# Optimization experiments

Measured on AMD Instinct MI355X. Metric: run time of the kernel, lower is better.

Reference implementation:

```python
import jax, jax.numpy as jnp
from jax import lax

D_MODEL = 1024
BATCH = 4
SEQ = 4096
DEPTH = 4

GRID_W = 64
CTX_LEN = 256
N_BRANCH = 3
BRANCH_WIDTH = D_MODEL // 2
RET_HEADS = 4
RET_HEAD_DIM = BRANCH_WIDTH // RET_HEADS
RET_WIDTH = RET_HEADS * RET_HEAD_DIM
RET_CHUNK = 128
LRU_WIDTH = BRANCH_WIDTH
LRU_BLOCKS = 8
LRU_BLOCK = LRU_WIDTH // LRU_BLOCKS
LRU_CONV = 4
LRU_CONV_PAD_LEFT = 1
LRU_C = 8.0
ATT_HEAD_DIM = 64
ATT_Q_HEADS = BRANCH_WIDTH // ATT_HEAD_DIM
ATT_KV_HEADS = 2
ATT_GROUP = ATT_Q_HEADS // ATT_KV_HEADS
ATT_WIDTH = ATT_Q_HEADS * ATT_HEAD_DIM
ATT_KV_WIDTH = ATT_KV_HEADS * ATT_HEAD_DIM
Q_BLOCK = 128
ROPE_THETA = 10000.0
D_FF = 256 * ((8 * D_MODEL // 3 + 255) // 256)
MACARON_WEIGHT = 0.5
N_SUB = 3
NORM_EPS = 1e-6
IN_SIZES = (RET_WIDTH, RET_WIDTH, RET_WIDTH, RET_WIDTH, LRU_WIDTH, LRU_WIDTH,
            ATT_WIDTH, ATT_KV_WIDTH, ATT_KV_WIDTH, N_BRANCH * D_MODEL)
D_IN = sum(IN_SIZES)


def _rms(x, g):
    xf = x.astype(jnp.float32)
    y = xf * lax.rsqrt(jnp.mean(xf * xf, axis=-1, keepdims=True) + NORM_EPS)
    return (y * g.astype(jnp.float32)).astype(x.dtype)


def _modulate(x, g, shift, scale):
    return _rms(x, g) * (1 + scale) + shift


def _swiglu(h, w_in, w_out):
    a, b = jnp.split(h @ w_in, 2, axis=-1)
    return (jax.nn.silu(a) * b) @ w_out


def _half_ffn(s, m, g, w_in, w_out):
    return MACARON_WEIGHT * m[:, 2] * _swiglu(_modulate(s, g, m[:, 0], m[:, 1]), w_in, w_out)


def _split_cols(z):
    offs = []
    acc = 0
    for s in IN_SIZES[:-1]:
        acc += s
        offs.append(acc)
    return jnp.split(z, offs, axis=-1)


def _heads(t, n_heads):
    return t.reshape(*t.shape[:-1], n_heads, t.shape[-1] // n_heads)


def _flip(t):
    return jnp.flip(t, axis=1)


def _same(t):
    return t


def _rope_half(x, ang):
    x1, x2 = jnp.split(x, 2, axis=-1)
    cos = jnp.cos(ang)[None, :, None, :].astype(x.dtype)
    sin = jnp.sin(ang)[None, :, None, :].astype(x.dtype)
    return jnp.concatenate([x1 * cos - x2 * sin, x1 * sin + x2 * cos], axis=-1)


def _axial_rope(x, rows, cols):
    half = x.shape[-1] // 2
    freqs = ROPE_THETA ** (-jnp.arange(0, half, 2, dtype=jnp.float32) / half)
    xr, xc = jnp.split(x, 2, axis=-1)
    return jnp.concatenate([_rope_half(xr, rows[:, None] * freqs[None]),
                            _rope_half(xc, cols[:, None] * freqs[None])], axis=-1)


def _retention_chunks(q, k, v, log_gamma, s0):
    B, L, H, _ = q.shape
    dv = v.shape[-1]
    n = L // RET_CHUNK
    pos = jnp.arange(RET_CHUNK, dtype=jnp.float32)
    diff = pos[:, None] - pos[None, :]
    lg = log_gamma.astype(jnp.float32)
    intra = jnp.where(diff[None] >= 0,
                      jnp.exp(jnp.maximum(diff, 0.0)[None] * lg[:, None, None]), 0.0).astype(q.dtype)
    q_decay = jnp.exp((pos[:, None] + 1.0) * lg[None]).astype(q.dtype)
    k_decay = jnp.exp((RET_CHUNK - 1.0 - pos)[:, None] * lg[None]).astype(q.dtype)
    s_decay = jnp.exp(RET_CHUNK * lg).astype(q.dtype)

    def to_chunks(t):
        return t.reshape(B, n, RET_CHUNK, *t.shape[2:]).swapaxes(0, 1)

    def step(s, blk):
        qc, kc, vc = blk
        scores = jnp.einsum('bihd,bjhd->bhij', qc, kc) * intra
        inner = jnp.einsum('bhij,bjhe->bihe', scores, vc)
        cross = jnp.einsum('bihd,bhde->bihe', qc, s) * q_decay[None, :, :, None]
        s_new = s * s_decay[None, :, None, None] + jnp.einsum(
            'bjhd,bjhe->bhde', kc * k_decay[None, :, :, None], vc)
        return s_new, inner + cross

    s_fin, out = lax.scan(step, s0, (to_chunks(q), to_chunks(k), to_chunks(v)))
    return out.swapaxes(0, 1).reshape(B, L, H, dv), s_fin


def _bidir_retention(qc, kc, vc, ql, kl, vl, log_gamma):
    s0 = jnp.zeros((ql.shape[0], RET_HEADS, RET_HEAD_DIM, RET_HEAD_DIM), ql.dtype)
    outs_c, outs_l = [], []
    for d in range(2):
        f = _flip if d else _same
        oc, sc = _retention_chunks(f(qc), f(kc), f(vc), log_gamma[d], s0)
        ol, _ = _retention_chunks(f(ql), f(kl), f(vl), log_gamma[d], sc)
        outs_c.append(f(oc))
        outs_l.append(f(ol))
    return outs_c[0] + outs_c[1], outs_l[0] + outs_l[1]


def _head_norm(y, g):
    yf = y.astype(jnp.float32)
    mu = jnp.mean(yf, axis=-1, keepdims=True)
    var = jnp.mean(jnp.square(yf - mu), axis=-1, keepdims=True)
    yn = ((yf - mu) * lax.rsqrt(var + NORM_EPS)).reshape(*y.shape[:2], -1)
    return (yn * g.astype(jnp.float32)).astype(y.dtype)


def _conv_centred(x, w, b):
    L = x.shape[1]
    xp = jnp.pad(x, ((0, 0), (LRU_CONV_PAD_LEFT, LRU_CONV - 1 - LRU_CONV_PAD_LEFT), (0, 0)))
    y = b
    for j in range(LRU_CONV):
        y = y + xp[:, j:j + L] * w[j]
    return y


def _block_diag(x, w, b):
    B, L, _ = x.shape
    y = jnp.einsum('blnc,ncd->blnd', x.reshape(B, L, LRU_BLOCKS, LRU_BLOCK), w)
    return y.reshape(B, L, LRU_WIDTH) + b


def _rglru_scan(x, w_a, b_a, w_x, b_x, lam, h0):
    r = jax.nn.sigmoid(_block_diag(x, w_a, b_a))
    i = jax.nn.sigmoid(_block_diag(x, w_x, b_x))
    log_a = (-LRU_C * r * jax.nn.softplus(-lam)).astype(jnp.float32)
    a = jnp.exp(log_a)
    u = jnp.sqrt(-jnp.expm1(2.0 * log_a)) * (i * x).astype(jnp.float32)

    def combine(p, q):
        a1, b1 = p
        a2, b2 = q
        return a1 * a2, a2 * b1 + b2

    a_cum, b_cum = lax.associative_scan(combine, (a, u), axis=1)
    h = b_cum + a_cum * h0[:, None]
    return h, h[:, -1]


def _bidir_rglru(xc, xl, w_a, b_a, w_x, b_x, lam):
    h0 = jnp.zeros((xl.shape[0], LRU_WIDTH), jnp.float32)
    outs_c, outs_l = [], []
    for d in range(2):
        f = _flip if d else _same
        hc, sc = _rglru_scan(f(xc), w_a[d], b_a[d], w_x[d], b_x[d], lam[d], h0)
        hl, _ = _rglru_scan(f(xl), w_a[d], b_a[d], w_x[d], b_x[d], lam[d], sc)
        outs_c.append(f(hc))
        outs_l.append(f(hl))
    return (outs_c[0] + outs_c[1]).astype(xc.dtype), (outs_l[0] + outs_l[1]).astype(xl.dtype)


def _attend(q, k, v):
    s = jnp.einsum('bqkgd,bskd->bkgqs', q, k).astype(jnp.float32) * (ATT_HEAD_DIM ** -0.5)
    p = jax.nn.softmax(s, axis=-1).astype(v.dtype)
    return jnp.einsum('bkgqs,bskd->bqkgd', p, v)


def _attend_blocks(q, k, v):
    B, T = q.shape[:2]
    nb = T // Q_BLOCK
    qb = q.reshape(B, nb, Q_BLOCK, ATT_KV_HEADS, ATT_GROUP, ATT_HEAD_DIM).swapaxes(0, 1)
    out = lax.map(lambda blk: _attend(blk, k, v), qb)
    return out.swapaxes(0, 1).reshape(B, T, ATT_WIDTH)


def _merge(y_ret, y_lru, y_att, gate_logits, w_branch, w_out):
    y = jnp.stack([y_ret, y_lru, y_att], axis=2)
    u = jnp.einsum('blnw,nwd->blnd', y, w_branch)
    g = jax.nn.sigmoid(gate_logits.reshape(*gate_logits.shape[:2], N_BRANCH, D_MODEL))
    return jnp.sum(g * u, axis=2) @ w_out


def _token_mix(hc, hl, p, rows, cols, ctx_out):
    rq_c, rk_c, rv_c, rg_c, lx_c, lz_c, aq_c, ak_c, av_c, gt_c = _split_cols(hc @ p['w_in'])
    rq_l, rk_l, rv_l, rg_l, lx_l, lz_l, aq_l, ak_l, av_l, gt_l = _split_cols(hl @ p['w_in'])
    k_scale = RET_HEAD_DIM ** -0.5
    ret_c, ret_l = _bidir_retention(
        _heads(rq_c, RET_HEADS), _heads(rk_c, RET_HEADS) * k_scale, _heads(rv_c, RET_HEADS),
        _axial_rope(_heads(rq_l, RET_HEADS), rows, cols),
        _axial_rope(_heads(rk_l, RET_HEADS) * k_scale, rows, cols),
        _heads(rv_l, RET_HEADS),
        jax.nn.log_sigmoid(p['ret_decay_logit']))
    lru_c, lru_l = _bidir_rglru(
        _conv_centred(lx_c, p['lru_conv_w'], p['lru_conv_b']),
        _conv_centred(lx_l, p['lru_conv_w'], p['lru_conv_b']),
        p['lru_w_a'], p['lru_b_a'], p['lru_w_x'], p['lru_b_x'], p['lru_lambda'])
    qc = _rms(_heads(aq_c, ATT_Q_HEADS), p['q_norm_g'])
    kc = _rms(_heads(ak_c, ATT_KV_HEADS), p['k_norm_g'])
    vc = _heads(av_c, ATT_KV_HEADS)
    ql = _axial_rope(_rms(_heads(aq_l, ATT_Q_HEADS), p['q_norm_g']), rows, cols)
    kl = _axial_rope(_rms(_heads(ak_l, ATT_KV_HEADS), p['k_norm_g']), rows, cols)
    vl = _heads(av_l, ATT_KV_HEADS)
    att_l = _attend_blocks(ql, jnp.concatenate([kc, kl], axis=1), jnp.concatenate([vc, vl], axis=1))
    y_l = _merge(_head_norm(ret_l, p['ret_norm_g']) * jax.nn.silu(rg_l),
                 jax.nn.gelu(lz_l) * lru_l, att_l, gt_l, p['w_branch'], p['w_out'])
    if not ctx_out:
        return y_l, None
    B, Lc = hc.shape[:2]
    att_c = _attend(qc.reshape(B, Lc, ATT_KV_HEADS, ATT_GROUP, ATT_HEAD_DIM), kc, vc).reshape(B, Lc, ATT_WIDTH)
    y_c = _merge(_head_norm(ret_c, p['ret_norm_g']) * jax.nn.silu(rg_c),
                 jax.nn.gelu(lz_c) * lru_c, att_c, gt_c, p['w_branch'], p['w_out'])
    return y_l, y_c


def setup_inputs(seed: int = 0) -> dict:
    key = jax.random.key(seed)
    ks = jax.random.split(key, 24)
    f32 = jnp.float32
    D = D_MODEL

    def nrm(k, shape, scale):
        return jax.random.normal(k, shape, f32) * scale

    gamma = 1.0 - 2.0 ** (-5.0 - jnp.arange(RET_HEADS, dtype=f32))
    ret_logit0 = jnp.log(gamma) - jnp.log1p(-gamma)
    u = jax.random.uniform(ks[12], (DEPTH, 2, LRU_WIDTH), f32, 0.9, 0.999)
    a0 = u ** (1.0 / LRU_C)
    lam = jnp.log(a0) - jnp.log1p(-a0)
    return {
        'x': nrm(ks[0], (BATCH, SEQ, D), 1.0),
        'c': nrm(ks[1], (BATCH, D), 1.0),
        'ctx': nrm(ks[2], (BATCH, CTX_LEN, D), 1.0),
        'c_ctx': nrm(ks[3], (D,), 1.0),
        'w_mod': nrm(ks[4], (DEPTH, D, N_SUB * 3 * D), 0.5 * D ** -0.5),
        'b_mod': nrm(ks[5], (DEPTH, N_SUB * 3 * D), 0.02),
        'norm_g': 1.0 + nrm(ks[6], (DEPTH, N_SUB, D), 0.02),
# ... rest of the reference not shown
```

## Files before the change

### kernel.hip

```cpp
#include <hip/hip_runtime.h>
#include <hip/hip_cooperative_groups.h>
#include <hip/hip_bf16.h>
#include <cstdio>
#include <cstdint>
#include <cmath>
namespace cg = cooperative_groups;
namespace pg8 {
#define PG8_LAS __attribute__((address_space(3)))
typedef unsigned short bf16_t;
typedef short bf16x8 __attribute__((ext_vector_type(8)));
typedef float f32x4 __attribute__((ext_vector_type(4)));
typedef unsigned u32x4 __attribute__((ext_vector_type(4)));
constexpr int BM = 256, BK = 64, HALF = 128, HTB = HALF * BK * 2  , STAGE_BYTES = 8 * HTB, NXCD = 8, WGM = 4;

__host__ __device__ __forceinline__ int lds_byte(int r, int c) { const int st = (r >> 4) * 2 + (c >> 5), rr = r & 15, cc = c & 31, ob = rr * 64 + cc * 2; return st * 1024 + (ob ^ (((ob >> 9) & 1) << 5)); }
__host__ __device__ __forceinline__ void stage_rc(int b, int& R, int& C) { const int st = b / 1024, sb = b % 1024, swz = sb ^ (((sb >> 9) & 1) << 5); R = (st >> 1) * 16 + swz / 64; C = (st & 1) * 32 + (swz % 64) / 2; }
__host__ __device__ __forceinline__ int perm32(int rho) { const int n = rho >> 4, i = rho & 15; return 8 * (i >> 2) + 4 * n + (i & 3); }

struct Unit { int pm, pn, k0, nk; };
struct Gemm { const bf16_t* A; const bf16_t* Bt; int M, N, K; };

struct StaticOrder {
    int nM, nN, nwg, G, c;
    __host__ __device__ void init(int M, int N, int G_, int c_) { nM = M / BM; nN = N / BM; nwg = nM * nN; G = G_; c = c_; }
// ... 816 lines not shown
    for (int it = 0; it < 2; ++it) { const int task = tid + 512 * it; const int j = task & 127, pr = task >> 7; const int c = (pr & 3) + (pr >> 2) * 8;
        const bf16* p = Z + (size_t)(r0 + j) * DIN + zc + h * 128;
        float a[8], bq[8]; unpack8(*(const v4u*)(p + 8 * c), a); unpack8(*(const v4u*)(p + 8 * (c + 4)), bq);
        float sc = scl; if (decmode == 1) sc *= __expf(lgdec * (float)(127 - j)); else if (decmode == 2) sc *= __expf(lgdec * (float)j);
        if (ROPE && lat) { const int t = t0 + j; const int pos = (c < 8) ? (t >> 6) : (t & 63);
#pragma unroll
            for (int e = 0; e < 8; ++e) { const int fi = (c & 3) * 8 + e; const float cs = ra[(pos * 32 + fi) * 2], sn = ra[(pos * 32 + fi) * 2 + 1];
                const float x1 = a[e], x2 = bq[e]; a[e] = x1 * cs - x2 * sn; bq[e] = x1 * sn + x2 * cs; } }
        if (TRANSPOSED) {
#pragma unroll
            for (int e = 0; e < 8; ++e) { dst[(8 * c + e) * RLDP + j] = (bf16)f2bf(a[e] * sc); dst[(8 * (c + 4) + e) * RLDP + j] = (bf16)f2bf(bq[e] * sc); }
        } else {
            v4u w; w.x = pk2(a[0] * sc, a[1] * sc); w.y = pk2(a[2] * sc, a[3] * sc); w.z = pk2(a[4] * sc, a[5] * sc); w.w = pk2(a[6] * sc, a[7] * sc);
            *(LAS v4u*)(dst + j * RLDP + 8 * c) = w;
            w.x = pk2(bq[0] * sc, bq[1] * sc); w.y = pk2(bq[2] * sc, bq[3] * sc); w.z = pk2(bq[4] * sc, bq[5] * sc); w.w = pk2(bq[6] * sc, bq[7] * sc);
            *(LAS v4u*)(dst + j * RLDP + 8 * (c + 4)) = w;
        } }
}
__device__ __forceinline__ void wave_mm(f32x4 (&acc)[8], const LAS bf16* Am, int row0, const LAS bf16* Bm, int lane) {
    const int r = lane & 15, g = lane >> 4;
#pragma unroll
    for (int ks = 0; ks < 4; ++ks) { const bf16x8 a = *(const LAS bf16x8*)(Am + (row0 + r) * RLDP + ks * 32 + g * 8);
#pragma unroll
        for (int nt = 0; nt < 8; ++nt) { const bf16x8 bfr = *(const LAS bf16x8*)(Bm + (nt * 16 + r) * RLDP + ks * 32 + g * 8);
            acc[nt] = __builtin_amdgcn_mfma_f32_16x16x32_bf16(a, bfr, acc[nt], 0, 0, 0); } }
}
__device__ __forceinline__ int ret_chain_pos(int d, int cidx) { return d == 0 ? cidx : (cidx == 1 ? 0 : (cidx == 0 ? 1 : 35 - cidx)); }

__device__ __forceinline__ void ret_stage_k_both(const bf16* Z, int r0, int h, bool lat, int t0, const float* ra, float scl, float lgf, float lgb, LAS bf16* dstf, LAS bf16* dstb, int tid) {
#pragma unroll
    for (int it = 0; it < 2; ++it) { const int task = tid + 512 * it; const int j = task & 127, pr = task >> 7; const int c = (pr & 3) + (pr >> 2) * 8;
        const bf16* p = Z + (size_t)(r0 + j) * DIN + ZC_RK + h * 128;
        float a[8], bq[8]; unpack8(*(const v4u*)(p + 8 * c), a); unpack8(*(const v4u*)(p + 8 * (c + 4)), bq);
        const float sf = scl * __expf(lgf * (float)(127 - j)), sb = scl * __expf(lgb * (float)j);
        if (lat) { const int t = t0 + j; const int pos = (c < 8) ? (t >> 6) : (t & 63);
#pragma unroll
            for (int e = 0; e < 8; ++e) { const int fi = (c & 3) * 8 + e; const float cs = ra[(pos * 32 + fi) * 2], sn = ra[(pos * 32 + fi) * 2 + 1];
                const float x1 = a[e], x2 = bq[e]; a[e] = x1 * cs - x2 * sn; bq[e] = x1 * sn + x2 * cs; } }
#pragma unroll
        for (int e = 0; e < 8; ++e) { dstf[(8 * c + e) * RLDP + j] = (bf16)f2bf(a[e] * sf); dstf[(8 * (c + 4) + e) * RLDP + j] = (bf16)f2bf(bq[e] * sf);
                                      dstb[(8 * c + e) * RLDP + j] = (bf16)f2bf(a[e] * sb); dstb[(8 * (c + 4) + e) * RLDP + j] = (bf16)f2bf(bq[e] * sb); } }
}
__device__ __forceinline__ void ret_u_item(const AH A, int l, int item, LAS unsigned char* lds, int tid, int wave, int lane) {
    unsigned char* ws = A.ws(); const bf16* Z = (const bf16*)(ws + WS_Z); const float* ra = (const float*)(ws + WS_ROPE);
    const int cidx = item % 34, bh = item / 34, b = bh >> 2, h = bh & 3;
    const int pf = ret_chain_pos(0, cidx), pb = ret_chain_pos(1, cidx);
    const bool lat = cidx >= 2; const int r0 = b * SROW + cidx * 128, t0 = (cidx - 2) * 128;
    const float lgf = log_sigmoid_f(A.in(I_RETLOGIT)[(l * 2 + 0) * 4 + h]), lgb = log_sigmoid_f(A.in(I_RETLOGIT)[(l * 2 + 1) * 4 + h]);
    LAS bf16* Ktf = (LAS bf16*)lds; LAS bf16* Ktb = (LAS bf16*)(lds + RBUF); LAS bf16* Vt = (LAS bf16*)(lds + 2 * RBUF);
    ret_stage_k_both(Z, r0, h, lat, t0, ra, 0.08838834764831845f, lgf, lgb, Ktf, Ktb, tid);
    ret_stage_pair<true, false>(Z, r0, ZC_RV, h, false, 0, ra, 1.0f, 0.f, 0, Vt, tid);
    __syncthreads();
    const int g = lane >> 4, c = lane & 15;
    f32x4 accf[8], accb[8];
#pragma unroll
    for (int nt = 0; nt < 8; ++nt) { accf[nt] = (f32x4){0.f, 0.f, 0.f, 0.f}; accb[nt] = (f32x4){0.f, 0.f, 0.f, 0.f}; }
    if (pf != 33) wave_mm(accf, Vt, wave * 16, Ktf, lane);
    if (pb != 33) wave_mm(accb, Vt, wave * 16, Ktb, lane);
    __syncthreads();
    LAS bf16* stg = (LAS bf16*)lds + wave * (16 * RLDP);
#pragma unroll 1
    for (int d = 0; d < 2; ++d) { const int p = d ? pb : pf;
        if (p == 33) continue;
#pragma unroll
        for (int nt = 0; nt < 8; ++nt)
#pragma unroll
            for (int jj = 0; jj < 4; ++jj) stg[(4 * g + jj) * RLDP + nt * 16 + c] = (bf16)f2bf(d ? accb[nt][jj] : accf[nt][jj]);
        LDS_WAIT(); asm volatile("" ::: "memory");
        bf16* U = (bf16*)(ws + WS_U) + ((size_t)((b * 4 + h) * 2 + d) * 34 + p) * 16384 + (size_t)(wave * 16) * 128;
#pragma unroll
        for (int it = 0; it < 4; ++it) { const int id = lane + 64 * it, rr = id >> 4, ch = id & 15;
            *(v4u*)(U + rr * 128 + ch * 8) = *(const LAS v4u*)(stg + rr * RLDP + ch * 8); }
        LDS_WAIT(); asm volatile("" ::: "memory"); }
    __syncthreads();
}
__device__ __forceinline__ void ret_scan_item(const AH A, int l, int item, int tid) {
    unsigned char* ws = A.ws();
    const int bhd = item >> 3, sl = item & 7; const int d = bhd & 1, h = (bhd >> 1) & 3;
    const float lg = log_sigmoid_f(A.in(I_RETLOGIT)[(l * 2 + d) * 4 + h]); const float sdec = __expf(128.0f * lg);
    const v2u* U = (const v2u*)((const bf16*)(ws + WS_U) + (size_t)bhd * 34 * 16384) + sl * 512 + tid;
    v2u* S = (v2u*)((bf16*)(ws + WS_SIN) + (size_t)bhd * 34 * 16384) + sl * 512 + tid;
    f32x4 s = (f32x4){0.f, 0.f, 0.f, 0.f};
#pragma unroll 1
    for (int p0 = 0; p0 < 33; p0 += 11) { v2u u[11];
#pragma unroll
        for (int i = 0; i < 11; ++i) u[i] = U[(size_t)(p0 + i) * 4096];
#pragma unroll
        for (int i = 0; i < 11; ++i) { v2u w; w.x = pk2(s.x, s.y); w.y = pk2(s.z, s.w); S[(size_t)(p0 + i) * 4096] = w;
            const f32x4 uf = (f32x4){bflo(u[i].x), bfhi(u[i].x), bflo(u[i].y), bfhi(u[i].y)}; s = s * sdec + uf; } }
    { v2u w; w.x = pk2(s.x, s.y); w.y = pk2(s.z, s.w); S[(size_t)33 * 4096] = w; }
}
__device__ __forceinline__ void ret_out_item(const AH A, int l, int item, LAS unsigned char* lds, int tid, int wave, int lane) {
    unsigned char* ws = A.ws(); const bf16* Z = (const bf16*)(ws + WS_Z); const float* ra = (const float*)(ws + WS_ROPE);
    const int cidx = item % 34, bh = item / 34, b = bh >> 2, h = bh & 3;
    const bool lat = cidx >= 2; const int r0 = b * SROW + cidx * 128, t0 = (cidx - 2) * 128;
    const float lgf = log_sigmoid_f(A.in(I_RETLOGIT)[(l * 2 + 0) * 4 + h]) * 1.4426950408889634f, lgb = log_sigmoid_f(A.in(I_RETLOGIT)[(l * 2 + 1) * 4 + h]) * 1.4426950408889634f;
    LAS bf16* Qs = (LAS bf16*)lds; LAS bf16* Ks = (LAS bf16*)(lds + RBUF); LAS bf16* Vt = (LAS bf16*)(lds + 2 * RBUF); LAS bf16* Ss = (LAS bf16*)(lds + 3 * RBUF);
    const bf16* SINf = (const bf16*)(ws + WS_SIN) + ((size_t)((b * 4 + h) * 2 + 0) * 34 + ret_chain_pos(0, cidx)) * 16384;
    const bf16* SINb = (const bf16*)(ws + WS_SIN) + ((size_t)((b * 4 + h) * 2 + 1) * 34 + ret_chain_pos(1, cidx)) * 16384;
    ret_stage_pair<false, true>(Z, r0, ZC_RQ, h, lat, t0, ra, 1.0f, 0.f, 0, Qs, tid);
    ret_stage_pair<false, true>(Z, r0, ZC_RK, h, lat, t0, ra, 0.08838834764831845f, 0.f, 0, Ks, tid);
    ret_stage_pair<true, false>(Z, r0, ZC_RV, h, false, 0, ra, 1.0f, 0.f, 0, Vt, tid);
#pragma unroll
    for (int it = 0; it < 4; ++it) { const int task = tid + 512 * it, row = task >> 4, ch = task & 15; *(LAS v4u*)(Ss + row * RLDP + ch * 8) = *(const v4u*)(SINf + row * 128 + ch * 8); }
    v4u sbv[4];
#pragma unroll
    for (int it = 0; it < 4; ++it) { const int task = tid + 512 * it, row = task >> 4, ch = task & 15; sbv[it] = *(const v4u*)(SINb + row * 128 + ch * 8); }
    __syncthreads();
    const int g = lane >> 4, c = lane & 15, i0 = wave * 16 + 4 * g;
    f32x4 accs[8], acco[8];
#pragma unroll
    for (int nt = 0; nt < 8; ++nt) { accs[nt] = (f32x4){0.f, 0.f, 0.f, 0.f}; acco[nt] = (f32x4){0.f, 0.f, 0.f, 0.f}; }
    wave_mm(accs, Qs, wave * 16, Ks, lane);
    wave_mm(acco, Qs, wave * 16, Ss, lane);
#pragma unroll
    for (int jj = 0; jj < 4; ++jj) { const float qd = __builtin_amdgcn_exp2f(lgf * (float)(i0 + jj + 1));
#pragma unroll
        for (int nt = 0; nt < 8; ++nt) acco[nt][jj] *= qd; }
    int i0w = i0; asm volatile("" : "+v"(i0w));
#pragma unroll
    for (int nt = 0; nt < 8; ++nt)
#pragma unroll
        for (int jj = 0; jj < 4; ++jj) { const int diff = (i0w + jj) - (nt * 16 + c);
            const float w = diff > 0 ? __builtin_amdgcn_exp2f(lgf * (float)diff) : (diff < 0 ? __builtin_amdgcn_exp2f(lgb * (float)(-diff)) : 2.0f);
            accs[nt][jj] *= w; }
    __syncthreads();
#pragma unroll
    for (int nt = 0; nt < 8; ++nt)
#pragma unroll
        for (int jj = 0; jj < 4; ++jj) Ks[(i0 + jj) * RLDP + nt * 16 + c] = (bf16)f2bf(accs[nt][jj]);
#pragma unroll
    for (int it = 0; it < 4; ++it) { const int task = tid + 512 * it, row = task >> 4, ch = task & 15; *(LAS v4u*)(Ss + row * RLDP + ch * 8) = sbv[it]; }
    __syncthreads();
#pragma unroll
    for (int nt = 0; nt < 8; ++nt) accs[nt] = (f32x4){0.f, 0.f, 0.f, 0.f};
    wave_mm(accs, Qs, wave * 16, Ss, lane);
#pragma unroll
    for (int jj = 0; jj < 4; ++jj) { const float qd = __builtin_amdgcn_exp2f(lgb * (float)(128 - (i0 + jj)));
#pragma unroll
        for (int nt = 0; nt < 8; ++nt) acco[nt][jj] += qd * accs[nt][jj]; }
    wave_mm(acco, Ks, wave * 16, Vt, lane);
    const float* gn = A.in(I_RETG) + (size_t)l * 512 + h * 128;
// ... 1 lines not shown
    float gnv[8];
#pragma unroll
    for (int nt = 0; nt < 8; ++nt) gnv[nt] = gn[nt * 16 + c];
#pragma unroll
    for (int jj = 0; jj < 4; ++jj) {
        float s1 = 0.f;
#pragma unroll
        for (int nt = 0; nt < 8; ++nt) s1 += acco[nt][jj];
        s1 += shx(s1, 1, lane); s1 += shx(s1, 2, lane); s1 += shx(s1, 4, lane); s1 += shx(s1, 8, lane);
        const float mu = s1 * (1.0f / 128.0f); float s2 = 0.f;
#pragma unroll
        for (int nt = 0; nt < 8; ++nt) { const float dlt = acco[nt][jj] - mu; s2 += dlt * dlt; }
        s2 += shx(s2, 1, lane); s2 += shx(s2, 2, lane); s2 += shx(s2, 4, lane); s2 += shx(s2, 8, lane);
        const float rstd = rsqrtf(s2 * (1.0f / 128.0f) + NORM_EPS);
#pragma unroll
        for (int nt = 0; nt < 8; ++nt) Qs[(i0 + jj) * RLDP + nt * 16 + c] = (bf16)f2bf((acco[nt][jj] - mu) * rstd * gnv[nt]);
    }
    LDS_WAIT(); asm volatile("" ::: "memory");
#pragma unroll
    for (int it = 0; it < 4; ++it) { const int id = lane + 64 * it, rr = wave * 16 + (id >> 4), ch = id & 15; const size_t row = (size_t)(r0 + rr);
        float yv[8], rg[8]; unpack8(*(const LAS v4u*)(Qs + rr * RLDP + ch * 8), yv); unpack8(*(const v4u*)(Z + row * DIN + ZC_RG + h * 128 + ch * 8), rg);
#pragma unroll
        for (int e = 0; e < 8; ++e) yv[e] *= rg[e] * sigmoidf_(rg[e]);
        v4u w; w.x = pk2(yv[0], yv[1]); w.y = pk2(yv[2], yv[3]); w.z = pk2(yv[4], yv[5]); w.w = pk2(yv[6], yv[7]);
        *(v4u*)(Y + row * 512 + h * 128 + ch * 8) = w; }
    __syncthreads();
}
constexpr int XLDP = 68;
constexpr int XWAVE_BYTES = 64 * XLDP * 4;
__device__ __forceinline__ float gelu_tanh(float x) { const float u = 0.7978845608028654f * (x + 0.044715f * x * x * x); const float th = 1.0f - 2.0f * __builtin_amdgcn_rcpf(1.0f + __expf(2.0f * u)); return 0.5f * x * (1.0f + th); }
__device__ __forceinline__ int lru_chain_pos(int d, int c64) { return d == 0 ? c64 : (c64 < 4 ? 3 - c64 : 71 - c64); }

struct LruFrag { bf16x8 ba[2], bx[2]; };
__device__ __forceinline__ LruFrag lru_frag_load(const unsigned char* ws, int l, int dir, int blk, int nt, int lane) {
    const int g = lane >> 4, c = lane & 15; LruFrag f;
    const bf16* wa = (const bf16*)(ws + (size_t)(l & 1) * WS_WSET + WS_LRUW) + (size_t)((0 * 2 + dir) * 8 + blk) * 4096 + (nt * 16 + c) * 64 + g * 8;
    const bf16* wx = (const bf16*)(ws + (size_t)(l & 1) * WS_WSET + WS_LRUW) + (size_t)((1 * 2 + dir) * 8 + blk) * 4096 + (nt * 16 + c) * 64 + g * 8;
#pragma unroll
    for (int ks = 0; ks < 2; ++ks) { f.ba[ks] = *(const bf16x8*)(wa + ks * 32); f.bx[ks] = *(const bf16x8*)(wx + ks * 32); }
    return f;
}
template <int DIR, bool FINAL>
__device__ __forceinline__ void lru_dir(const AH A, int l, int b, int c64, int blk, int nt, const bf16x8 (&af)[4][2], const float (&xv)[16], float (&hs)[16], int lane,
                                        const LruFrag& fr, float b_a, float b_x, float lam, float hin) {
    unsigned char* ws = A.ws();
    const int g = lane >> 4, c = lane & 15; const int ch = blk * 64 + nt * 16 + c;
    f32x4 accr[4], acci[4];
#pragma unroll
    for (int mt = 0; mt < 4; ++mt) { accr[mt] = (f32x4){0.f, 0.f, 0.f, 0.f}; acci[mt] = (f32x4){0.f, 0.f, 0.f, 0.f};
#pragma unroll
        for (int ks = 0; ks < 2; ++ks) { accr[mt] = __builtin_amdgcn_mfma_f32_16x16x32_bf16(af[mt][ks], fr.ba[ks], accr[mt], 0, 0, 0);
                                         acci[mt] = __builtin_amdgcn_mfma_f32_16x16x32_bf16(af[mt][ks], fr.bx[ks], acci[mt], 0, 0, 0); } }
    const float sp = fmaxf(-lam, 0.f) + log1pf(__expf(-fabsf(lam)));
    float a_[16], u_[16];
#pragma unroll
    for (int q = 0; q < 16; ++q) { const int mt = q >> 2, jj = q & 3;
        const float r = sigmoidf_(accr[mt][jj] + b_a), ii = sigmoidf_(acci[mt][jj] + b_x);
        const float la = -8.0f * r * sp; a_[q] = __expf(la);
        const float x2 = 2.0f * la;
        const float em = -x2 * (1.0f + x2 * (0.5f + x2 * (0.16666667f + x2 * (0.041666668f + x2 * (0.0083333338f + x2 * 0.0013888889f)))));
        u_[q] = __builtin_amdgcn_sqrtf(em) * (ii * xv[q]); }
    float P = 1.f, H = 0.f;
#pragma unroll
    for (int qi = 0; qi < 16; ++qi) { const int q = DIR ? 15 - qi : qi; H = a_[q] * H + u_[q]; P *= a_[q]; }
    float Pg[4], Hg[4];
#pragma unroll
    for (int k = 0; k < 4; ++k) { Pg[k] = shi(P, c + 16 * k); Hg[k] = shi(H, c + 16 * k); }
    if (!FINAL) {
        const int p = lru_chain_pos(DIR, c64);
        const size_t idx = ((size_t)((b * 2 + DIR) * 68 + p)) * 512 + ch;
        float Hc, Pc = (Pg[0] * Pg[1]) * (Pg[2] * Pg[3]);
        if (DIR == 0) Hc = ((Hg[0] * Pg[1] + Hg[1]) * Pg[2] + Hg[2]) * Pg[3] + Hg[3];
        else          Hc = ((Hg[3] * Pg[2] + Hg[2]) * Pg[1] + Hg[1]) * Pg[0] + Hg[0];
        if (g == 0) { float* S = (float*)(ws + WS_SUMM); S[idx * 2] = Pc; S[idx * 2 + 1] = Hc; }
    } else {
        float s0, s1, s2, s3;
        if (DIR == 0) { s0 = hin; s1 = s0 * Pg[0] + Hg[0]; s2 = s1 * Pg[1] + Hg[1]; s3 = s2 * Pg[2] + Hg[2]; }
        else          { s3 = hin; s2 = s3 * Pg[3] + Hg[3]; s1 = s2 * Pg[2] + Hg[2]; s0 = s1 * Pg[1] + Hg[1]; }
        float h = (g == 0) ? s0 : (g == 1) ? s1 : (g == 2) ? s2 : s3;
#pragma unroll
        for (int qi = 0; qi < 16; ++qi) { const int q = DIR ? 15 - qi : qi; h = a_[q] * h + u_[q]; hs[q] += h; }
    }
}
template <bool FINAL>
__device__ __forceinline__ void lru_task(const AH A, int l, int b, int c64, int blk, LAS unsigned char* lds, int wave, int lane, int half) {
    unsigned char* ws = A.ws(); const bf16* Z = (const bf16*)(ws + WS_Z);
    LAS float* xs = (LAS float*)(lds + wave * XWAVE_BYTES);
    const int r0 = b * SROW + c64 * 64;
    const int seq_lo = (c64 < 4) ? b * SROW : b * SROW + LCTX, seq_hi = (c64 < 4) ? b * SROW + LCTX : (b + 1) * SROW;
    const int g = lane >> 4, c = lane & 15;
    const int cgx = lane & 7, tg = lane >> 3, ch0 = blk * 64 + cgx * 8;
    v4u raw[11];
#pragma unroll
    for (int q = 0; q < 11; ++q) { const int row = r0 + tg * 8 - 1 + q;
        raw[q] = (row >= seq_lo && row < seq_hi) ? *(const v4u*)(Z + (size_t)row * DIN + ZC_LX + ch0) : (v4u){0u, 0u, 0u, 0u}; }
    f32x4 cwv[4][2], cbv[2];
#pragma unroll
    for (int e2 = 0; e2 < 2; ++e2) { cbv[e2] = *(const f32x4*)(A.in(I_CONVB) + l * 512 + ch0 + 4 * e2);
#pragma unroll
        for (int j = 0; j < 4; ++j) cwv[j][e2] = *(const f32x4*)(A.in(I_CONVW) + (l * 4 + j) * 512 + ch0 + 4 * e2); }
    float pba[2][2], pbx[2][2], plam[2][2], phin[2][2];
#pragma unroll
    for (int nti = 0; nti < 2; ++nti)
#pragma unroll
        for (int d = 0; d < 2; ++d) { const int ch = blk * 64 + (2 * half + nti) * 16 + c; const int pidx = (l * 2 + d) * 512 + ch;
            pba[nti][d] = A.in(I_LBA)[pidx]; pbx[nti][d] = A.in(I_LBX)[pidx]; plam[nti][d] = A.in(I_LAM)[pidx];
            phin[nti][d] = FINAL ? ((const float*)(ws + WS_HIN))[((size_t)((b * 2 + d) * 68 + lru_chain_pos(d, c64))) * 512 + ch] : 0.f; }
    LruFrag fcur = lru_frag_load(ws, l, 0, blk, 2 * half, lane);
    {
        float xw[4][8];
#pragma unroll
        for (int q = 0; q < 3; ++q) unpack8(raw[q], xw[q]);
#pragma unroll
        for (int tt = 0; tt < 8; ++tt) { unpack8(raw[tt + 3], xw[3]);
            float y[8];
#pragma unroll
            for (int e = 0; e < 8; ++e) { float sacc = cbv[e >> 2][e & 3];
#pragma unroll
                for (int j = 0; j < 4; ++j) sacc += cwv[j][e >> 2][e & 3] * xw[j][e];
                y[e] = sacc; }
            LAS f32x4* o = (LAS f32x4*)(xs + (tg * 8 + tt) * XLDP + cgx * 8);
            o[0] = (f32x4){y[0], y[1], y[2], y[3]}; o[1] = (f32x4){y[4], y[5], y[6], y[7]};
#pragma unroll
            for (int e = 0; e < 8; ++e) { xw[0][e] = xw[1][e]; xw[1][e] = xw[2][e]; xw[2][e] = xw[3][e]; } }
    }
    LDS_WAIT(); asm volatile("" ::: "memory");
    bf16x8 af[4][2];
    { const int m = lane & 15, gq = m >> 2, jq = m & 3, kq = (lane >> 4) * 8;
#pragma unroll
      for (int mt = 0; mt < 4; ++mt) { const int tok = 16 * gq + 4 * mt + jq;
#pragma unroll
          for (int ks = 0; ks < 2; ++ks) { const LAS f32x4* s = (const LAS f32x4*)(xs + tok * XLDP + ks * 32 + kq); const f32x4 v0 = s[0], v1 = s[1];
              v4u w; w.x = pk2(v0.x, v0.y); w.y = pk2(v0.z, v0.w); w.z = pk2(v1.x, v1.y); w.w = pk2(v1.z, v1.w); af[mt][ks] = __builtin_bit_cast(bf16x8, w); } } }
#pragma unroll
    for (int nti = 0; nti < 2; ++nti) { const int nt = 2 * half + nti;
        float xv[16], hs[16];
#pragma unroll
        for (int q = 0; q < 16; ++q) { xv[q] = xs[(16 * g + q) * XLDP + nt * 16 + c]; hs[q] = 0.f; }
        const LruFrag f1 = lru_frag_load(ws, l, 1, blk, nt, lane);
        lru_dir<0, FINAL>(A, l, b, c64, blk, nt, af, xv, hs, lane, fcur, pba[nti][0], pbx[nti][0], plam[nti][0], phin[nti][0]);
        if (nti == 0) fcur = lru_frag_load(ws, l, 0, blk, nt + 1, lane);
        lru_dir<1, FINAL>(A, l, b, c64, blk, nt, af, xv, hs, lane, f1, pba[nti][1], pbx[nti][1], plam[nti][1], phin[nti][1]);
        if (FINAL) {
#pragma unroll
            for (int q = 0; q < 16; ++q) xs[(16 * g + q) * XLDP + nt * 16 + c] = hs[q]; }
    }
    if (FINAL) {
        LDS_WAIT(); asm volatile("" ::: "memory");
        bf16* Y = (bf16*)(ws + WS_Y) + (size_t)MTOK * 512;
#pragma unroll
        for (int it = 0; it < 4; ++it) { const int id = lane + 64 * it, tok = id >> 2, chn = 4 * half + (id & 3); const size_t row = (size_t)(r0 + tok);
            const LAS f32x4* sp = (const LAS f32x4*)(xs + tok * XLDP + chn * 8); const f32x4 h0 = sp[0], h1 = sp[1];
            float lz[8]; unpack8(*(const v4u*)(Z + row * DIN + ZC_LZ + blk * 64 + chn * 8), lz);
            v4u w; w.x = pk2(gelu_tanh(lz[0]) * h0.x, gelu_tanh(lz[1]) * h0.y); w.y = pk2(gelu_tanh(lz[2]) * h0.z, gelu_tanh(lz[3]) * h0.w);
            w.z = pk2(gelu_tanh(lz[4]) * h1.x, gelu_tanh(lz[5]) * h1.y); w.w = pk2(gelu_tanh(lz[6]) * h1.z, gelu_tanh(lz[7]) * h1.w);
            *(v4u*)(Y + row * 512 + blk * 64 + chn * 8) = w; }
    }
    LDS_WAIT(); asm volatile("" ::: "memory");
}
__device__ __forceinline__ void lru_scan(const AH A, int tid, int G) {
    unsigned char* ws = A.ws(); const float* S = (const float*)(ws + WS_SUMM); float* HIN = (float*)(ws + WS_HIN);
    const int cpb = (4096 + G - 1) / G;
    for (int chain = blockIdx.x * cpb + tid; tid < cpb && chain < 4096; chain += 4096) { const int bd = chain >> 9, ch = chain & 511; float h = 0.f;
        typedef float f32x2s __attribute__((ext_vector_type(2)));
#pragma unroll 1
        for (int p0 = 0; p0 < 68; p0 += 17) { f32x2s ph_[17];
#pragma unroll
            for (int i = 0; i < 17; ++i) ph_[i] = *(const f32x2s*)(S + ((size_t)(bd * 68 + p0 + i) * 512 + ch) * 2);
#pragma unroll
            for (int i = 0; i < 17; ++i) { HIN[(size_t)(bd * 68 + p0 + i) * 512 + ch] = h; h = ph_[i].x * h + ph_[i].y; } } }
}

#define EN(k) (((MASK) >> (k)) & 1)
template <int MASK> __global__ void __launch_bounds__(NWAVES * 64, 2) fwd_kernel(Args args) {
    extern __shared__ __attribute__((aligned(16))) unsigned char lds_raw[];
    LAS unsigned char* lds0 = (LAS unsigned char*)lds_raw;
    cg::grid_group grid = cg::this_grid();
    { const unsigned* aw = (const unsigned*)&args; const int tid = threadIdx.x; if (tid < 54) ((LAS unsigned*)(lds0 + ARGS_LDS_OFF))[tid] = aw[tid];
      if (tid >= 64 && tid < 66) ((LAS unsigned*)(lds0 + ARGS_LDS_OFF + 256))[tid - 64] = 0u; }
    __syncthreads();
    XcdBarrier xbar = xcd_barrier_post((unsigned*)args.ws, (volatile LAS unsigned*)(lds0 + ARGS_LDS_OFF + 256), threadIdx.x == 0);
    const int ph_lo = args.ph_lo, ph_hi = args.ph_hi;
    const int wave0 = __builtin_amdgcn_readfirstlane((int)threadIdx.x >> 6);
#ifndef PROBE_MASK
#define PROBE_MASK 0
#endif
#ifndef PROBE_SUB
#define PROBE_SUB 0
#endif
#define SUBOFF(bit) (rep && ((PROBE_SUB) & (bit)))
#define PROBE_HIT(ph) ((PROBE_MASK) != 0 && ((ph) == 0 ? (((PROBE_MASK) >> 13) & 1) : (ph) == 53 ? (((PROBE_MASK) >> 14) & 1) : (((PROBE_MASK) >> (((ph) - 1) % 13)) & 1)))
    for (int ph2 = 2 * ph_lo; ph2 < 2 * ph_hi; ++ph2) {
        const int ph = ph2 >> 1, rep = ph2 & 1;
        if (rep && !PROBE_HIT(ph)) continue;
        if (ph2 != 2 * ph_lo) {
            if (ph_lo < 0) grid.sync();
            else { int mk2_ = -1; asm volatile("" : "+s"(mk2_)); const bool t0_ = (wave0 == 0) && (__builtin_amdgcn_mbcnt_hi(mk2_, __builtin_amdgcn_mbcnt_lo(mk2_, 0)) == 0); xcd_barrier(xbar, t0_); }
        }
#define PH_PROLOG int wv_ = wave0; int mk_ = -1; asm volatile("" : "+s"(wv_), "+s"(mk_)); int tid = wv_ * 64 + (int)__builtin_amdgcn_mbcnt_hi(mk_, __builtin_amdgcn_mbcnt_lo(mk_, 0)); int G = gridDim.x, bx = blockIdx.x; asm volatile("" : "+s"(G), "+s"(bx)); \
        unsigned ldsi = (unsigned)(unsigned long long)lds0; asm volatile("" : "+s"(ldsi)); LAS unsigned char* lds = (LAS unsigned char*)(unsigned long long)ldsi; \
        const AH AHv{(const LAS unsigned*)(lds + ARGS_LDS_OFF)}; const int lane = tid & 63, wave = wv_; \
        const int gw = bx * NWAVES + wave, NGW = G * NWAVES; (void)gw; (void)NGW; (void)lane; (void)wave; (void)G; (void)bx; (void)tid;
        if (EN(13) && ph == 0) { PH_PROLOG phase_p0(AHv, lds, tid, G); __syncthreads(); convert_layer(AHv, 0, 0, CV_NIT, lds, gw, NGW, wave, lane); }
        else if (EN(14) && ph == 53) { PH_PROLOG final_rows(AHv, gw, NGW, lane); }
        else {
            const int l = (ph - 1) / 13, k = (ph - 1) - l * 13; const bool last = (l == DEPTH - 1);
#define ws (AHv.ws())
#define HN ((bf16*)(ws + WS_HN))
#define Zb ((bf16*)(ws + WS_Z))
#define X ((float*)(ws + WS_X))
#define modbuf ((const float*)(ws + WS_MOD))
            if (EN(0) && k == 0) { PH_PROLOG norm_rows(AHv, l, 0, gw, NGW, lane, l > 0 ? 11 : 0, modbuf + (size_t)(l > 0 ? l - 1 : 0) * 5 * MODW + 4 * MODW + 2 * 3072 + 2048, 0.5f); }
            else if (EN(3) && k == 3) { PH_PROLOG norm_rows(AHv, l, 1, gw, NGW, lane, 11, modbuf + (size_t)l * 5 * MODW + 4 * MODW + 0 * 3072 + 2048, 0.5f); }
            else if (EN(10) && k == 10) { PH_PROLOG norm_rows(AHv, l, 2, gw, NGW, lane, last ? 0 : 4, modbuf + (size_t)l * 5 * MODW + 4 * MODW + 1 * 3072 + 2048, 1.0f); }
            else if (EN(1) && (k == 1 || k == 11)) { PH_PROLOG const int j = (k == 1) ? 0 : 1;
                pg8::Gemm gm{HN, (const bf16*)(ws + (size_t)(l & 1) * WS_WSET + WS_WFI) + (size_t)j * 5632 * 1024, MTOK, 5632, 1024};
                pg8::EpiSwiglu E{Zb};
                if (last && k == 11) { pg8::LastLayerOrder S; S.init(5632, G, bx, 0); pg8::gemm_phase<1024, pg8::EpiSwiglu, pg8::LastLayerOrder, true, true>(lds, gm, S, E, tid); }
                else { pg8::StaticOrder S; S.init(MTOK, 5632, G, bx); pg8::gemm_phase<1024, pg8::EpiSwiglu, pg8::StaticOrder, true, true>(lds, gm, S, E, tid); } }
            else if (EN(2) && (k == 2 || k == 12)) { PH_PROLOG const int j = (k == 2) ? 0 : 1, sub = (k == 2) ? 0 : 2;
                pg8::Gemm gm{Zb, (const bf16*)(ws + (size_t)(l & 1) * WS_WSET + WS_WFO) + (size_t)j * 1024 * DFF, MTOK, 1024, DFF};
                pg8::EpiResid E{X, modbuf + (size_t)l * 5 * MODW + sub * 3072 + 2048, rep ? 0.0f : 0.5f, (float*)(ws + WS_PARTC)};
                if (last && k == 12) { pg8::LatOrder S{G, bx}; pg8::gemm_phase<DFF, pg8::EpiResid, pg8::LatOrder, true, true>(lds, gm, S, E, tid); }
                else { pg8::SplitOrder S{G, bx, 11, 4}; pg8::gemm_phase<DFF, pg8::EpiResid, pg8::SplitOrder, true, true>(lds, gm, S, E, tid); } }
            else if (EN(4) && k == 4) { PH_PROLOG
                pg8::Gemm gm{HN, (const bf16*)(ws + (size_t)(l & 1) * WS_WSET + WS_WIN), MTOK, DIN, 1024};
                pg8::EpiZ E{Zb, DIN};
                if (last) { pg8::LastLayerOrder S; S.init(DIN, G, bx, 28); pg8::gemm_phase<1024, pg8::EpiZ, pg8::LastLayerOrder, true, true>(lds, gm, S, E, tid); }
                else { pg8::StaticOrder S; S.init(MTOK, DIN, G, bx); pg8::gemm_phase<1024, pg8::EpiZ, pg8::StaticOrder, true, true>(lds, gm, S, E, tid); } }
            else if (EN(5) && k == 5) { PH_PROLOG
                if (!SUBOFF(1)) prep_qk(AHv, l, gw, NGW, lane);
                if (!SUBOFF(2)) for (int it = bx; it < 544; it += G) ret_u_item(AHv, l, it, lds, tid, wave, lane);
                __syncthreads();
                if (!SUBOFF(4)) { PH_PROLOG
                    const int H = 2 * 272, n3 = (544 > 2 * G && 544 <= 3 * G) ? 544 - 2 * G : 0, nb = G - n3;
                    for (int hi = bx; hi < H; hi += (bx < n3) ? H : nb) { const int li = hi >> 1; lru_task<false>(AHv, l, li / 68, li % 68, wave, lds, wave, lane, hi & 1); } } }
            else if (EN(6) && k == 6) { PH_PROLOG
                for (int it = bx; it < 256; it += G) ret_scan_item(AHv, l, it, tid);
                lru_scan(AHv, tid, G);
                const int nunits = last ? 512 : 544;
                for (int i = 0;; ++i) { const int u = i * G + bx; if (u >= nunits) break;
                    long qrow0, kvrow0; int hq, kvh, NT;
                    if (u < 512) { const int combo = u & 7, j = u >> 3; const int b = combo >> 1; kvh = combo & 1; hq = kvh * 4 + (j & 3); const int qb = j >> 2;
                        qrow0 = (long)b * SROW + LCTX + qb * 256; kvrow0 = (long)b * SROW; NT = 68; }
                    else { const int v = u - 512; const int b = v >> 3; hq = v & 7; kvh = hq >> 2; qrow0 = (long)b * SROW; kvrow0 = qrow0; NT = 4; }
                    attn_body::attn_unit<8>(qrow0, kvrow0, hq, kvh, NT, (const attn_body::bf16*)(ws + WS_QN), (const attn_body::bf16*)(ws + WS_KN), (const attn_body::bf16*)(Zb + ZC_AV),
                                            (attn_body::bf16*)((bf16*)(ws + WS_Y) + (size_t)2 * MTOK * 512), (char*)lds, tid); } }
            else if ((EN(7) || EN(15)) && k == 7) { PH_PROLOG
                const int nret = last ? 512 : 544, nlru = last ? 256 : 272;
                if (EN(7) && !SUBOFF(8)) for (int it = bx; it < nret; it += G) { const int item = last ? ((it >> 5) * 34 + 2 + (it & 31)) : it; ret_out_item(AHv, l, item, lds, tid, wave, lane); }
                __syncthreads();
                if (EN(15) && !SUBOFF(16)) { PH_PROLOG
                    const int H = 2 * nlru, n3 = (nret > 2 * G && nret <= 3 * G) ? nret - 2 * G : 0, nb = G - n3;
                    for (int hi = bx; hi < H; hi += (bx < n3) ? H : nb) { const int li = hi >> 1; const int b = last ? (li >> 6) : (li / 68), c64 = last ? (4 + (li & 63)) : (li % 68);
                        lru_task<true>(AHv, l, b, c64, wave, lds, wave, lane, hi & 1); } } }
            else if (EN(8) && k == 8) { PH_PROLOG
                pg8::Gemm gm{(const bf16*)(ws + WS_Y), (const bf16*)(ws + (size_t)(l & 1) * WS_WSET + WS_WB), 3 * MTOK, 3 * 1024, 512}; pg8::MergeOrder S{G, bx, last ? 1 : 0};
                pg8::EpiMerge E{Zb, HN};
                pg8::gemm_phase<512, pg8::EpiMerge, pg8::MergeOrder, true, true>(lds, gm, S, E, tid);
                if (!last) {
                    const int nsec = (272 > G) ? ((272 - G < G) ? 272 - G : 0) : 0;
                    if (bx >= nsec) convert_layer(AHv, l + 1, 0, CV_NIT, lds, (bx - nsec) * NWAVES + wave, (G - nsec) * NWAVES, wave, lane); } }
            else if (EN(9) && k == 9) { PH_PROLOG
                pg8::Gemm gm{HN, (const bf16*)(ws + (size_t)(l & 1) * WS_WSET + WS_WO), MTOK, 1024, 1024};
                pg8::EpiResid E{X, modbuf + (size_t)l * 5 * MODW + 1 * 3072 + 2048, rep ? 0.0f : 1.0f, (float*)(ws + WS_PARTC)};
                if (last) { pg8::LatOrder S{G, bx}; pg8::gemm_phase<1024, pg8::EpiResid, pg8::LatOrder, true, true>(lds, gm, S, E, tid); }
                else { pg8::SplitOrder S{G, bx, 4, 4}; pg8::gemm_phase<1024, pg8::EpiResid, pg8::SplitOrder, true, true>(lds, gm, S, E, tid); } }
        }
#undef ws
#undef HN
#undef Zb
#undef X
#undef modbuf
    }
}

#ifndef MK_N_LAUNCHES
#define MK_N_LAUNCHES 1
#endif
#if MK_N_LAUNCHES == 1
#define FULLK fwd_kernel<0xffff>
#else
template <int MASK> static void launch_one(int grid, const Args& a, hipStream_t stream) {
    static bool init = false;
    if (!init) { (void)hipFuncSetAttribute((const void*)fwd_kernel<MASK>, hipFuncAttributeMaxDynamicSharedMemorySize, LDS_BYTES); init = true; }
    hipLaunchKernelGGL(fwd_kernel<MASK>, dim3(grid), dim3(NWAVES * 64), LDS_BYTES, stream, a);
}
#endif
extern "C" void kernel_launch(void* const* d_in, const int* in_sizes, int n_in, void* d_out, int out_size, void* d_ws, size_t ws_size, hipStream_t stream) {
    static int grid = 0;
    if (grid == 0) {
        if (n_in != 24 || ws_size < WS_END) { fprintf(stderr, "kernel_launch: unexpected n_in %d / ws %zu (need %zu)\n", n_in, ws_size, (size_t)WS_END); grid = -1; return; }
        int dev = 0, cus = 0;
        (void)hipGetDevice(&dev); (void)hipDeviceGetAttribute(&cus, hipDeviceAttributeMultiprocessorCount, dev);
#if MK_N_LAUNCHES == 1
        int per_cu = 0;
        (void)hipFuncSetAttribute((const void*)FULLK, hipFuncAttributeMaxDynamicSharedMemorySize, LDS_BYTES);
        if (hipOccupancyMaxActiveBlocksPerMultiprocessor(&per_cu, (const void*)FULLK, NWAVES * 64, LDS_BYTES) != hipSuccess || per_cu < 1) per_cu = 1;
        (void)hipGetLastError();
        grid = cus * per_cu;
#else
        grid = cus;
#endif
        if (grid <= 0) grid = 256;
    }
    if (grid < 0) return;
    (void)hipMemsetAsync(d_ws, 0, 16384, stream);
    Args a{};
// ... 29 lines not shown
```

Before: 6.442 ms.

## Cache LRU gate values across passes and store retention chunk states in fp32

The LRU summary pass now writes per-element log-decay and input terms as packed bf16 into spare workspace (the HN and PARTC buffers). A new lru_final pass reloads them, so the second pass skips re-running the conv, gate GEMMs and sigmoids that lru_task<true> recomputed. Separately, retention U chunk states are written directly as fp32 from the accumulators, dropping the LDS staging and bf16 packing, and the scan reads fp32. This trades recompute for extra global traffic (doubled U size plus the LA/LU buffers), relies on HN/PARTC being free at that point, and rounds the cached gate values to bf16.

New measurement: 6.415 ms. Within noise of the previous version (-0.4%).

```diff
diff --git a/kernel.hip b/kernel.hip
--- a/kernel.hip
+++ b/kernel.hip
@@ -892,42 +892,33 @@
     ret_stage_pair<true, false>(Z, r0, ZC_RV, h, false, 0, ra, 1.0f, 0.f, 0, Vt, tid);
     __syncthreads();
     const int g = lane >> 4, c = lane & 15;
-    f32x4 accf[8], accb[8];
-#pragma unroll
-    for (int nt = 0; nt < 8; ++nt) { accf[nt] = (f32x4){0.f, 0.f, 0.f, 0.f}; accb[nt] = (f32x4){0.f, 0.f, 0.f, 0.f}; }
-    if (pf != 33) wave_mm(accf, Vt, wave * 16, Ktf, lane);
-    if (pb != 33) wave_mm(accb, Vt, wave * 16, Ktb, lane);
-    __syncthreads();
-    LAS bf16* stg = (LAS bf16*)lds + wave * (16 * RLDP);
 #pragma unroll 1
     for (int d = 0; d < 2; ++d) { const int p = d ? pb : pf;
         if (p == 33) continue;
+        f32x4 acc[8];
+#pragma unroll
+        for (int nt = 0; nt < 8; ++nt) acc[nt] = (f32x4){0.f, 0.f, 0.f, 0.f};
+        wave_mm(acc, Vt, wave * 16, d ? Ktb : Ktf, lane);
+        float* U = (float*)(ws + WS_U) + ((size_t)((b * 4 + h) * 2 + d) * 34 + p) * 16384;
 #pragma unroll
         for (int nt = 0; nt < 8; ++nt)
 #pragma unroll
-            for (int jj = 0; jj < 4; ++jj) stg[(4 * g + jj) * RLDP + nt * 16 + c] = (bf16)f2bf(d ? accb[nt][jj] : accf[nt][jj]);
-        LDS_WAIT(); asm volatile("" ::: "memory");
-        bf16* U = (bf16*)(ws + WS_U) + ((size_t)((b * 4 + h) * 2 + d) * 34 + p) * 16384 + (size_t)(wave * 16) * 128;
-#pragma unroll
-        for (int it = 0; it < 4; ++it) { const int id = lane + 64 * it, rr = id >> 4, ch = id & 15;
-            *(v4u*)(U + rr * 128 + ch * 8) = *(const LAS v4u*)(stg + rr * RLDP + ch * 8); }
-        LDS_WAIT(); asm volatile("" ::: "memory"); }
+            for (int jj = 0; jj < 4; ++jj) U[(wave * 16 + 4 * g + jj) * 128 + nt * 16 + c] = acc[nt][jj]; }
     __syncthreads();
 }
 __device__ __forceinline__ void ret_scan_item(const AH A, int l, int item, int tid) {
     unsigned char* ws = A.ws();
     const int bhd = item >> 3, sl = item & 7; const int d = bhd & 1, h = (bhd >> 1) & 3;
     const float lg = log_sigmoid_f(A.in(I_RETLOGIT)[(l * 2 + d) * 4 + h]); const float sdec = __expf(128.0f * lg);
-    const v2u* U = (const v2u*)((const bf16*)(ws + WS_U) + (size_t)bhd * 34 * 16384) + sl * 512 + tid;
+    const f32x4* U = (const f32x4*)((const float*)(ws + WS_U) + (size_t)bhd * 34 * 16384) + sl * 512 + tid;
     v2u* S = (v2u*)((bf16*)(ws + WS_SIN) + (size_t)bhd * 34 * 16384) + sl * 512 + tid;
     f32x4 s = (f32x4){0.f, 0.f, 0.f, 0.f};
 #pragma unroll 1
-    for (int p0 = 0; p0 < 33; p0 += 11) { v2u u[11];
+    for (int p0 = 0; p0 < 33; p0 += 11) { f32x4 u[11];
 #pragma unroll
         for (int i = 0; i < 11; ++i) u[i] = U[(size_t)(p0 + i) * 4096];
 #pragma unroll
-        for (int i = 0; i < 11; ++i) { v2u w; w.x = pk2(s.x, s.y); w.y = pk2(s.z, s.w); S[(size_t)(p0 + i) * 4096] = w;
-            const f32x4 uf = (f32x4){bflo(u[i].x), bfhi(u[i].x), bflo(u[i].y), bfhi(u[i].y)}; s = s * sdec + uf; } }
+        for (int i = 0; i < 11; ++i) { v2u w; w.x = pk2(s.x, s.y); w.y = pk2(s.z, s.w); S[(size_t)(p0 + i) * 4096] = w; s = s * sdec + u[i]; } }
     { v2u w; w.x = pk2(s.x, s.y); w.y = pk2(s.z, s.w); S[(size_t)33 * 4096] = w; }
 }
 __device__ __forceinline__ void ret_out_item(const AH A, int l, int item, LAS unsigned char* lds, int tid, int wave, int lane) {
@@ -1035,11 +1026,11 @@
         for (int ks = 0; ks < 2; ++ks) { accr[mt] = __builtin_amdgcn_mfma_f32_16x16x32_bf16(af[mt][ks], fr.ba[ks], accr[mt], 0, 0, 0);
                                          acci[mt] = __builtin_amdgcn_mfma_f32_16x16x32_bf16(af[mt][ks], fr.bx[ks], acci[mt], 0, 0, 0); } }
     const float sp = fmaxf(-lam, 0.f) + log1pf(__expf(-fabsf(lam)));
-    float a_[16], u_[16];
+    float a_[16], u_[16], la_[16];
 #pragma unroll
     for (int q = 0; q < 16; ++q) { const int mt = q >> 2, jj = q & 3;
         const float r = sigmoidf_(accr[mt][jj] + b_a), ii = sigmoidf_(acci[mt][jj] + b_x);
-        const float la = -8.0f * r * sp; a_[q] = __expf(la);
+        const float la = -8.0f * r * sp; a_[q] = __expf(la); la_[q] = la;
         const float x2 = 2.0f * la;
         const float em = -x2 * (1.0f + x2 * (0.5f + x2 * (0.16666667f + x2 * (0.041666668f + x2 * (0.0083333338f + x2 * 0.0013888889f)))));
         u_[q] = __builtin_amdgcn_sqrtf(em) * (ii * xv[q]); }
@@ -1056,6 +1047,13 @@
         if (DIR == 0) Hc = ((Hg[0] * Pg[1] + Hg[1]) * Pg[2] + Hg[2]) * Pg[3] + Hg[3];
         else          Hc = ((Hg[3] * Pg[2] + Hg[2]) * Pg[1] + Hg[1]) * Pg[0] + Hg[0];
         if (g == 0) { float* S = (float*)(ws + WS_SUMM); S[idx * 2] = Pc; S[idx * 2 + 1] = Hc; }
+        const size_t e0 = ((((size_t)((b * 68 + c64) * 8 + blk) * 4 + nt) * 2 + DIR) * 64 + lane) * 16;
+        bf16* LA = (bf16*)(ws + WS_HN) + e0; bf16* LU = (bf16*)(ws + WS_PARTC) + e0;
+        v4u w;
+        w.x = pk2(la_[0], la_[1]); w.y = pk2(la_[2], la_[3]); w.z = pk2(la_[4], la_[5]); w.w = pk2(la_[6], la_[7]); *(v4u*)LA = w;
+        w.x = pk2(la_[8], la_[9]); w.y = pk2(la_[10], la_[11]); w.z = pk2(la_[12], la_[13]); w.w = pk2(la_[14], la_[15]); *(v4u*)(LA + 8) = w;
+        w.x = pk2(u_[0], u_[1]); w.y = pk2(u_[2], u_[3]); w.z = pk2(u_[4], u_[5]); w.w = pk2(u_[6], u_[7]); *(v4u*)LU = w;
+        w.x = pk2(u_[8], u_[9]); w.y = pk2(u_[10], u_[11]); w.z = pk2(u_[12], u_[13]); w.w = pk2(u_[14], u_[15]); *(v4u*)(LU + 8) = w;
     } else {
         float s0, s1, s2, s3;
         if (DIR == 0) { s0 = hin; s1 = s0 * Pg[0] + Hg[0]; s2 = s1 * Pg[1] + Hg[1]; s3 = s2 * Pg[2] + Hg[2]; }
@@ -1139,6 +1137,65 @@
             w.z = pk2(gelu_tanh(lz[4]) * h1.x, gelu_tanh(lz[5]) * h1.y); w.w = pk2(gelu_tanh(lz[6]) * h1.z, gelu_tanh(lz[7]) * h1.w);
             *(v4u*)(Y + row * 512 + blk * 64 + chn * 8) = w; }
     }
+    LDS_WAIT(); asm volatile("" ::: "memory");
+}
+template <int DIR>
+__device__ __forceinline__ void lru_apply(const float (&a_)[16], const float (&u_)[16], float hin, float (&hs)[16], int lane) {
+    const int g = lane >> 4, c = lane & 15;
+    float P = 1.f, H = 0.f;
+#pragma unroll
+    for (int qi = 0; qi < 16; ++qi) { const int q = DIR ? 15 - qi : qi; H = a_[q] * H + u_[q]; P *= a_[q]; }
+    float Pg[4], Hg[4];
+#pragma unroll
+    for (int k = 0; k < 4; ++k) { Pg[k] = shi(P, c + 16 * k); Hg[k] = shi(H, c + 16 * k); }
+    float s0, s1, s2, s3;
+    if (DIR == 0) { s0 = hin; s1 = s0 * Pg[0] + Hg[0]; s2 = s1 * Pg[1] + Hg[1]; s3 = s2 * Pg[2] + Hg[2]; }
+    else          { s3 = hin; s2 = s3 * Pg[3] + Hg[3]; s1 = s2 * Pg[2] + Hg[2]; s0 = s1 * Pg[1] + Hg[1]; }
+    float h = (g == 0) ? s0 : (g == 1) ? s1 : (g == 2) ? s2 : s3;
+#pragma unroll
+    for (int qi = 0; qi < 16; ++qi) { const int q = DIR ? 15 - qi : qi; h = a_[q] * h + u_[q]; hs[q] += h; }
+}
+__device__ __forceinline__ void lru_final(const AH A, int l, int b, int c64, int blk, LAS unsigned char* lds, int wave, int lane, int half) {
+    unsigned char* ws = A.ws(); const bf16* Z = (const bf16*)(ws + WS_Z);
+    LAS float* xs = (LAS float*)(lds + wave * XWAVE_BYTES);
+    const int r0 = b * SROW + c64 * 64;
+    const int g = lane >> 4, c = lane & 15;
+    float phin[2][2];
+#pragma unroll
+    for (int nti = 0; nti < 2; ++nti)
+#pragma unroll
+        for (int d = 0; d < 2; ++d) { const int ch = blk * 64 + (2 * half + nti) * 16 + c;
+            phin[nti][d] = ((const float*)(ws + WS_HIN))[((size_t)((b * 2 + d) * 68 + lru_chain_pos(d, c64))) * 512 + ch]; }
+    v4u wl[2][2][2], wu[2][2][2];
+#pragma unroll
+    for (int nti = 0; nti < 2; ++nti)
+#pragma unroll
+        for (int d = 0; d < 2; ++d) { const size_t e0 = ((((size_t)((b * 68 + c64) * 8 + blk) * 4 + (2 * half + nti)) * 2 + d) * 64 + lane) * 16;
+            const bf16* LA = (const bf16*)(ws + WS_HN) + e0; const bf16* LU = (const bf16*)(ws + WS_PARTC) + e0;
+            wl[nti][d][0] = *(const v4u*)LA; wl[nti][d][1] = *(const v4u*)(LA + 8); wu[nti][d][0] = *(const v4u*)LU; wu[nti][d][1] = *(const v4u*)(LU + 8); }
+#pragma unroll
+    for (int nti = 0; nti < 2; ++nti) { const int nt = 2 * half + nti;
+        float hs[16];
+#pragma unroll
+        for (int q = 0; q < 16; ++q) hs[q] = 0.f;
+#pragma unroll
+        for (int d = 0; d < 2; ++d) { float a_[16], u_[16];
+            unpack8(wl[nti][d][0], a_); unpack8(wl[nti][d][1], a_ + 8); unpack8(wu[nti][d][0], u_); unpack8(wu[nti][d][1], u_ + 8);
+#pragma unroll
+            for (int q = 0; q < 16; ++q) a_[q] = __expf(a_[q]);
+            if (d == 0) lru_apply<0>(a_, u_, phin[nti][0], hs, lane); else lru_apply<1>(a_, u_, phin[nti][1], hs, lane); }
+#pragma unroll
+        for (int q = 0; q < 16; ++q) xs[(16 * g + q) * XLDP + nt * 16 + c] = hs[q];
+    }
+    LDS_WAIT(); asm volatile("" ::: "memory");
+    bf16* Y = (bf16*)(ws + WS_Y) + (size_t)MTOK * 512;
+#pragma unroll
+    for (int it = 0; it < 4; ++it) { const int id = lane + 64 * it, tok = id >> 2, chn = 4 * half + (id & 3); const size_t row = (size_t)(r0 + tok);
+        const LAS f32x4* sp = (const LAS f32x4*)(xs + tok * XLDP + chn * 8); const f32x4 h0 = sp[0], h1 = sp[1];
+        float lz[8]; unpack8(*(const v4u*)(Z + row * DIN + ZC_LZ + blk * 64 + chn * 8), lz);
+        v4u w; w.x = pk2(gelu_tanh(lz[0]) * h0.x, gelu_tanh(lz[1]) * h0.y); w.y = pk2(gelu_tanh(lz[2]) * h0.z, gelu_tanh(lz[3]) * h0.w);
+        w.z = pk2(gelu_tanh(lz[4]) * h1.x, gelu_tanh(lz[5]) * h1.y); w.w = pk2(gelu_tanh(lz[6]) * h1.z, gelu_tanh(lz[7]) * h1.w);
+        *(v4u*)(Y + row * 512 + blk * 64 + chn * 8) = w; }
     LDS_WAIT(); asm volatile("" ::: "memory");
 }
 __device__ __forceinline__ void lru_scan(const AH A, int tid, int G) {
@@ -1236,7 +1293,7 @@
                 if (EN(15) && !SUBOFF(16)) { PH_PROLOG
                     const int H = 2 * nlru, n3 = (nret > 2 * G && nret <= 3 * G) ? nret - 2 * G : 0, nb = G - n3;
                     for (int hi = bx; hi < H; hi += (bx < n3) ? H : nb) { const int li = hi >> 1; const int b = last ? (li >> 6) : (li / 68), c64 = last ? (4 + (li & 63)) : (li % 68);
-                        lru_task<true>(AHv, l, b, c64, wave, lds, wave, lane, hi & 1); } } }
+                        lru_final(AHv, l, b, c64, wave, lds, wave, lane, hi & 1); } } }
             else if (EN(8) && k == 8) { PH_PROLOG
                 pg8::Gemm gm{(const bf16*)(ws + WS_Y), (const bf16*)(ws + (size_t)(l & 1) * WS_WSET + WS_WB), 3 * MTOK, 3 * 1024, 512}; pg8::MergeOrder S{G, bx, last ? 1 : 0};
                 pg8::EpiMerge E{Zb, HN};
```
